# Performance work log

Hardware: AMD Instinct MI355X
Metric: run time of the kernel (lower is better)

## Reference

```python
import math
import jax, jax.numpy as jnp
from jax import lax

D_MODEL = 1024
BATCH = 2
SEQ = 16384
DEPTH = 4

N_META = 16
CHUNK = 64
CONV_K = 4
N_BRANCH = 4
BRANCH_W = D_MODEL // 2

GDN_DK = 128
GDN_DV = 128
GDN_HEADS = BRANCH_W // GDN_DV

M2_HEADDIM = 64
M2_HEADS = BRANCH_W // M2_HEADDIM
M2_GROUPS = 2
M2_HPG = M2_HEADS // M2_GROUPS
M2_DSTATE = 128

HG_DK = 128
HG_HEADS = BRANCH_W // HG_DK
HG_DV = BRANCH_W // HG_HEADS

S5_GROUP = 16
S5_NG = BRANCH_W // S5_GROUP
S5_P = 64

ALPHA = (2 * DEPTH) ** 0.25
BETA_INIT = (8 * DEPTH) ** -0.25
LN_EPS = 1e-5
RMS_EPS = 1e-6

IN_SIZES = (
    3 * BRANCH_W,
    BRANCH_W,
    GDN_HEADS,
    GDN_HEADS,
    BRANCH_W + 2 * M2_GROUPS * M2_DSTATE,
    BRANCH_W,
    M2_HEADS,
    BRANCH_W,
    BRANCH_W,
    BRANCH_W,
    BRANCH_W,
    BRANCH_W,
    BRANCH_W,
    N_BRANCH * D_MODEL,
)
N_IN = sum(IN_SIZES)
IN_OFFSETS = tuple(sum(IN_SIZES[:i + 1]) for i in range(len(IN_SIZES) - 1))


def layer_norm(x, g, b):
    xf = x.astype(jnp.float32)
    mu = jnp.mean(xf, axis=-1, keepdims=True)
    var = jnp.mean(jnp.square(xf - mu), axis=-1, keepdims=True)
    return ((xf - mu) * lax.rsqrt(var + LN_EPS) * g + b).astype(x.dtype)


def rms_norm(t):
    return t * lax.rsqrt(jnp.mean(jnp.square(t), axis=-1, keepdims=True) + RMS_EPS)


def l2_norm(t):
    return t * lax.rsqrt(jnp.sum(jnp.square(t), axis=-1, keepdims=True) + RMS_EPS)


def heads(t, n):
    return t.reshape(t.shape[:-1] + (n, t.shape[-1] // n))


def causal_conv(x, w):
    L = x.shape[1]
    xp = jnp.pad(x, ((0, 0), (CONV_K - 1, 0), (0, 0)))
    out = xp[:, CONV_K - 1:] * w[CONV_K - 1]
    for j in range(CONV_K - 1):
        out = out + xp[:, j:j + L] * w[j]
    return out


def front_pad_chunks(t, pad):
    t = jnp.pad(t, ((0, 0), (pad, 0)) + ((0, 0),) * (t.ndim - 2))
    return t.reshape((t.shape[0], -1, CHUNK) + t.shape[2:])


def causal_mask(strict=False):
    i = jnp.arange(CHUNK)
    return (i[:, None] > i[None, :]) if strict else (i[:, None] >= i[None, :])


def gated_delta_rule(q, k, v, g, beta):
    L = q.shape[1]
    pad = (-L) % CHUNK
    prep = lambda t: jnp.moveaxis(front_pad_chunks(t, pad), 3, 1)
    q, k, v, g, beta = prep(q), prep(k), prep(v), prep(g), prep(beta)
    gc = jnp.cumsum(g, axis=-1)
    decay = jnp.exp(jnp.where(causal_mask(), gc[..., :, None] - gc[..., None, :], -jnp.inf))
    kb = k * beta[..., None]
    a = jnp.where(causal_mask(True), jnp.einsum('bhnid,bhnjd->bhnij', kb, k) * decay, 0.0)
    system = a + jnp.eye(CHUNK, dtype=a.dtype)
    u = lax.linalg.triangular_solve(system, v * beta[..., None], left_side=True, lower=True, unit_diagonal=True)
    w = lax.linalg.triangular_solve(system, kb * jnp.exp(gc)[..., None], left_side=True, lower=True, unit_diagonal=True)
    qk = jnp.einsum('bhnid,bhnjd->bhnij', q, k) * decay
    q_dec = q * jnp.exp(gc)[..., None]
    k_dec = k * jnp.exp(gc[..., -1:] - gc)[..., None]
    g_tot = jnp.exp(gc[..., -1])

    def step(S, inp):
        u_n, w_n, qk_n, qd_n, kd_n, gt_n = inp
        v_new = u_n - jnp.einsum('bhck,bhkv->bhcv', w_n, S)
        o_n = jnp.einsum('bhck,bhkv->bhcv', qd_n, S) + jnp.einsum('bhij,bhjv->bhiv', qk_n, v_new)
        S = S * gt_n[..., None, None] + jnp.einsum('bhck,bhcv->bhkv', kd_n, v_new)
        return S, o_n

    xs = tuple(jnp.moveaxis(t, 2, 0) for t in (u, w, qk, q_dec, k_dec, g_tot))
    S0 = jnp.zeros(q.shape[:2] + (q.shape[-1], v.shape[-1]), jnp.float32)
    _, o = lax.scan(step, S0, xs)
    o = jnp.moveaxis(o, 0, 2)
    o = jnp.moveaxis(o, 1, 3).reshape(o.shape[0], -1, o.shape[1], o.shape[-1])
    return o[:, pad:]


def ssd_chunked(xdt, a, Bm, Cm):
    L = xdt.shape[1]
    pad = (-L) % CHUNK
    X = front_pad_chunks(xdt, pad)
    Bsz, Nc = X.shape[:2]
    X = X.reshape(Bsz, Nc, CHUNK, M2_GROUPS, M2_HPG, M2_HEADDIM)
    Bc = front_pad_chunks(Bm, pad)
    Cc = front_pad_chunks(Cm, pad)
    a_cum = jnp.cumsum(front_pad_chunks(a, pad).reshape(Bsz, Nc, CHUNK, M2_GROUPS, M2_HPG), axis=2)
    diff = a_cum[:, :, :, None] - a_cum[:, :, None, :]
    Lmat = jnp.exp(jnp.where(causal_mask()[:, :, None, None], diff, -jnp.inf))
    CB = jnp.einsum('bnlgs,bnmgs->bnlmg', Cc, Bc)
    y_diag = jnp.einsum('bnlmgk,bnmgkp->bnlgkp', CB[..., None] * Lmat, X)
    decay_states = jnp.exp(a_cum[:, :, -1:] - a_cum)
    states = jnp.einsum('bnlgs,bnlgkp->bngkps', Bc, X * decay_states[..., None])
    chunk_decay = jnp.exp(a_cum[:, :, -1])

    def step(S, inp):
        st, dc = inp
        return S * dc[..., None, None] + st, S

    S0 = jnp.zeros((Bsz, M2_GROUPS, M2_HPG, M2_HEADDIM, M2_DSTATE), jnp.float32)
    _, S_start = lax.scan(step, S0, (jnp.moveaxis(states, 1, 0), jnp.moveaxis(chunk_decay, 1, 0)))
    S_start = jnp.moveaxis(S_start, 0, 1)
    y_off = jnp.einsum('bnlgs,bngkps->bnlgkp', Cc, S_start) * jnp.exp(a_cum)[..., None]
    y = (y_diag + y_off).reshape(Bsz, Nc * CHUNK, M2_HEADS, M2_HEADDIM)
    return y[:, pad:]


def hgrn2_chunked(q, log_f, k, i):
    L = q.shape[1]
    pad = (-L) % CHUNK
    prep = lambda t: jnp.moveaxis(front_pad_chunks(t, pad), 3, 1)
    q, log_f, k, i = prep(q), prep(log_f), prep(k), prep(i)
    Bsz, H, Nc = q.shape[:3]

    def intra(S, inp):
        q_t, f_t, k_t, i_t = inp
        S = S * f_t[..., None] + k_t[..., None] * i_t[..., None, :]
        return S, jnp.einsum('bhnk,bhnkv->bhnv', q_t, S)

    xs = tuple(jnp.moveaxis(t, 3, 0) for t in (q, jnp.exp(log_f), k, i))
    S_loc, o_intra = lax.scan(intra, jnp.zeros((Bsz, H, Nc, HG_DK, HG_DV), jnp.float32), xs)
    o_intra = jnp.moveaxis(o_intra, 0, 3)
    g_cum = jnp.cumsum(log_f, axis=3)
    chunk_decay = jnp.exp(g_cum[:, :, :, -1])

    def inter(S, inp):
        s_loc, dc = inp
        return S * dc[..., None] + s_loc, S

    _, S_start = lax.scan(inter, jnp.zeros((Bsz, H, HG_DK, HG_DV), jnp.float32),
                          (jnp.moveaxis(S_loc, 2, 0), jnp.moveaxis(chunk_decay, 2, 0)))
    S_start = jnp.moveaxis(S_start, 0, 2)
    o = o_intra + jnp.einsum('bhnck,bhnkv->bhncv', q * jnp.exp(g_cum), S_start)
    o = jnp.moveaxis(o, 1, 3).reshape(Bsz, Nc * CHUNK, H, HG_DV)
    return o[:, pad:]


def s5_ssm(u, A_re, A_im, B_re, B_im, C_re, C_im, D, log_dt):
    f = lambda t: t.astype(jnp.float32)
    A_re, A_im, B_re, B_im, C_re, C_im, D = map(f, (A_re, A_im, B_re, B_im, C_re, C_im, D))
    Bsz, L, _ = u.shape
    ug = u.reshape(Bsz, L, S5_NG, S5_GROUP)
    dt = jnp.exp(f(log_dt))[:, None]
    mag = jnp.exp(A_re * dt)
    lam_re, lam_im = mag * jnp.cos(A_im * dt), mag * jnp.sin(A_im * dt)
    den = jnp.square(A_re) + jnp.square(A_im)
    nr, ni = lam_re - 1.0, lam_im
    z_re, z_im = (nr * A_re + ni * A_im) / den, (ni * A_re - nr * A_im) / den
    Bb_re = z_re[..., None] * B_re - z_im[..., None] * B_im
    Bb_im = z_re[..., None] * B_im + z_im[..., None] * B_re
    bu_re = jnp.einsum('gpc,blgc->lbgp', Bb_re, ug)
    bu_im = jnp.einsum('gpc,blgc->lbgp', Bb_im, ug)
    a_re = jnp.broadcast_to(lam_re, (L, 1, S5_NG, S5_P))
    a_im = jnp.broadcast_to(lam_im, (L, 1, S5_NG, S5_P))

    def combine(e1, e2):
        a1r, a1i, b1r, b1i = e1
        a2r, a2i, b2r, b2i = e2
        return (a1r * a2r - a1i * a2i, a1r * a2i + a1i * a2r,
                a2r * b1r - a2i * b1i + b2r, a2r * b1i + a2i * b1r + b2i)

    _, _, x_re, x_im = lax.associative_scan(combine, (a_re, a_im, bu_re, bu_im), axis=0)
    y = jnp.einsum('gcp,lbgp->blgc', C_re, x_re) - jnp.einsum('gcp,lbgp->blgc', C_im, x_im)
    return y.reshape(Bsz, L, BRANCH_W) + D * u


def hybrid_layer(h, w_in, gdn_conv_w, gdn_A_log, gdn_dt_bias, gdn_norm_w,
                 m2_conv_w, m2_conv_b, m2_dt_bias, m2_A_log, m2_D, m2_norm_w,
                 hg_lb, hg_norm_w,
                 s5_A_re, s5_A_im, s5_B_re, s5_B_im, s5_C_re, s5_C_im, s5_D, s5_log_dt,
                 s5_glu_w1, s5_glu_w2, w_branch, w_out, ln_g, ln_b):
    f32 = lambda t: t.astype(jnp.float32)
    Bsz, L, _ = h.shape
    proj = h @ w_in
    (gdn_qkv, gdn_z, gdn_b, gdn_a, m2_xbc, m2_z, m2_dt,
     hg_q, hg_f, hg_i, hg_z, s5_u, s5_z, gates) = jnp.split(proj, IN_OFFSETS, axis=-1)

    qkv = jax.nn.silu(causal_conv(f32(gdn_qkv), f32(gdn_conv_w)))
    q, k, v = jnp.split(qkv, 3, axis=-1)
    q = l2_norm(heads(q, GDN_HEADS)) * GDN_DK ** -0.5
    k = l2_norm(heads(k, GDN_HEADS))
    v = heads(v, GDN_HEADS)
    beta = jax.nn.sigmoid(f32(gdn_b))
    g = -jnp.exp(f32(gdn_A_log)) * jax.nn.softplus(f32(gdn_a) + f32(gdn_dt_bias))
    o_a = gated_delta_rule(q, k, v, g, beta)
    y_a = (rms_norm(o_a) * f32(gdn_norm_w)).reshape(Bsz, L, BRANCH_W) * jax.nn.silu(f32(gdn_z))

    xbc = jax.nn.silu(causal_conv(f32(m2_xbc), f32(m2_conv_w)) + f32(m2_conv_b))
    xs, Bm, Cm = jnp.split(xbc, [BRANCH_W, BRANCH_W + M2_GROUPS * M2_DSTATE], axis=-1)
    xs = heads(xs, M2_HEADS)
    Bm, Cm = heads(Bm, M2_GROUPS), heads(Cm, M2_GROUPS)
    dt = jax.nn.softplus(f32(m2_dt) + f32(m2_dt_bias))
# ... rest of the reference not shown
```

## Files before the change

kernel.hip:

```cpp
#include <hip/hip_runtime.h>
#include <hip/hip_cooperative_groups.h>
#include <cstdio>
namespace cg = cooperative_groups;

typedef unsigned short bfu;
using bf16x8 = __attribute__((ext_vector_type(8))) short;
using f32x4 = __attribute__((ext_vector_type(4))) float;
using u16x4 = __attribute__((ext_vector_type(4))) unsigned short;
using u16x8 = __attribute__((ext_vector_type(8))) unsigned short;
#define DI __device__ __forceinline__
#define MFMA16(a, b, c) __builtin_amdgcn_mfma_f32_16x16x32_bf16((a), (b), (c), 0, 0, 0)

#ifndef PH_MASK
#define PH_MASK 0xFFFFFF
#endif
#ifndef MULTI_LAUNCH
#define MULTI_LAUNCH 0
#endif

constexpr int TR = 32896;
constexpr int NCHK = 257;
constexpr int LBATCH = 16448;
constexpr int LDS_BYTES = 73728;
constexpr int NPL = 18;
// ... 21 lines not shown
constexpr size_t OFF_Z = OFF_BAR + 16384;
constexpr size_t WS_NEEDED = OFF_Z + 33685504;
constexpr size_t OFF_PZ = OFF_P;
constexpr size_t OFF_U2 = OFF_P + 33685504;
constexpr size_t OFF_YS5 = OFF_U2 + 35651584;
constexpr size_t OFF_XLOC = OFF_X;
constexpr size_t OFF_XST = OFF_X + 35651584;

struct Params {
  const float* in[31];
  float* out;
  char* ws;
};

extern __shared__ __attribute__((aligned(16))) char g_smem[];
DI int tid_laundered() { int t = threadIdx.x; asm volatile("" : "+v"(t)); return t; }
DI int bid_laundered() { int b = blockIdx.x; asm volatile("" : "+s"(b)); return b; }
#define TIDX tid_laundered()
#define BIDX bid_laundered()


DI bfu f2bf(float x) { unsigned u = __float_as_uint(x); u += 0x7fffu + ((u >> 16) & 1u); return (bfu)(u >> 16); }
DI float bf2f(bfu b) { return __uint_as_float(((unsigned)b) << 16); }
DI float sigm(float x) { return 1.f / (1.f + __expf(-x)); }
DI float siluf(float x) { return x / (1.f + __expf(-x)); }
DI float softplusf(float x) { return x > 20.f ? x : log1pf(expf(x)); }
DI float wave_sum(float v) {
#pragma unroll
  for (int m = 32; m >= 1; m >>= 1) v += __shfl_xor(v, m);
  return v;
}
DI float wave_scan_incl(float s, int lane) {
#pragma unroll
  for (int d = 1; d < 64; d <<= 1) { float o = __shfl_up(s, d); if (lane >= d) s += o; }
  return s;
}

template <int NREP>
DI void gemm_stage(const bfu* __restrict__ A, int lda, const bfu* __restrict__ Bt, int ldb, int kt, char* buf, int tid) {
#pragma unroll
  for (int i = 0; i < 2; ++i) {
    int b = tid * 16 + i * 4096; int r = b >> 6, c = (b & 63) >> 1;
    __builtin_amdgcn_global_load_lds((const unsigned*)(A + (long)r * lda + kt + c), (unsigned*)(buf + b), 16, 0, 0);
  }
#pragma unroll
  for (int i = 0; i < NREP / 2; ++i) {
    int b = tid * 16 + i * 4096; int r = b >> 6, c = (b & 63) >> 1;
    __builtin_amdgcn_global_load_lds((const unsigned*)(Bt + (long)r * ldb + kt + c), (unsigned*)(buf + 8192 + b), 16, 0, 0);
  }
}
template <int NREP>
DI void gemm_tile(f32x4 (&acc)[4][NREP], const bfu* __restrict__ A, int lda, const bfu* __restrict__ Bt, int ldb, int K) {
  const int tid = TIDX, lane = tid & 63, wid = tid >> 6, wr = wid >> 1, wc = wid & 1, fr = lane & 15, fq = lane >> 4;
  __syncthreads();
  gemm_stage<NREP>(A, lda, Bt, ldb, 0, g_smem, tid);
  int cur = 0;
  for (int kt = 0; kt < K; kt += 32) {
    asm volatile("s_waitcnt vmcnt(0)" ::: "memory");
    __syncthreads();
    if (kt + 32 < K) gemm_stage<NREP>(A, lda, Bt, ldb, kt + 32, g_smem + (cur ^ 1) * 16384, tid);
    const char* SA = g_smem + cur * 16384;
    const char* SB = SA + 8192;
    bf16x8 af[4], bfr[NREP];
#pragma unroll
    for (int m = 0; m < 4; ++m) af[m] = *(const bf16x8*)(SA + (wr * 64 + m * 16 + fr) * 64 + fq * 16);
#pragma unroll
    for (int n = 0; n < NREP; ++n) bfr[n] = *(const bf16x8*)(SB + (wc * (NREP * 16) + n * 16 + fr) * 64 + fq * 16);
#pragma unroll
    for (int m = 0; m < 4; ++m)
#pragma unroll
      for (int n = 0; n < NREP; ++n) acc[m][n] = MFMA16(af[m], bfr[n], acc[m][n]);
    cur ^= 1;
  }
}
template <int NREP>
DI void zero_acc(f32x4 (&acc)[4][NREP]) {
#pragma unroll
  for (int m = 0; m < 4; ++m)
#pragma unroll
    for (int n = 0; n < NREP; ++n) acc[m][n] = f32x4{0.f, 0.f, 0.f, 0.f};
}
#define ACC_FOREACH(NREP_, ...)                                                                \
  {                                                                                              \
    const int lane_ = TIDX & 63, wid_ = TIDX >> 6, wr_ = wid_ >> 1, wc_ = wid_ & 1; \
    const int fr_ = lane_ & 15, fq_ = lane_ >> 4;                                                \
    _Pragma("unroll") for (int m = 0; m < 4; ++m) _Pragma("unroll") for (int n = 0; n < NREP_; ++n) \
        _Pragma("unroll") for (int j = 0; j < 4; ++j) {                                          \
      const int trow = wr_ * 64 + m * 16 + fq_ * 4 + j;                                          \
      const int tcol = wc_ * (NREP_ * 16) + n * 16 + fr_;                                        \
      __VA_ARGS__                                                                                \
    }                                                                                            \
  }

DI void phase_tables(const Params& p) {
  const int gtid = BIDX * 256 + TIDX, gth = gridDim.x * 256;
  float2* LP = (float2*)(p.ws + OFF_LP);
  float2* BB = (float2*)(p.ws + OFF_BB);
  for (int idx = gtid; idx < 4 * 32 * 64; idx += gth) {
    int l = idx >> 11, g = (idx >> 6) & 31;
    float dt = expf(p.in[24][l * 32 + g]);
    float are = p.in[17][idx], aim = p.in[18][idx];
    float e1 = are * dt, a1 = aim * dt;
    for (int d = 0; d <= 16; ++d) {
      float mag = expf((float)d * e1), ang = (float)d * a1;
      LP[(long)idx * 17 + d] = make_float2(mag * cosf(ang), mag * sinf(ang));
    }
    float mag = expf(e1);
    float lre = mag * cosf(a1), lim = mag * sinf(a1);
    float den = are * are + aim * aim;
    float nr = lre - 1.f, ni = lim;
    float zre = (nr * are + ni * aim) / den, zim = (ni * are - nr * aim) / den;
    for (int c = 0; c < 16; ++c) {
      float bre = p.in[19][(long)idx * 16 + c], bim = p.in[20][(long)idx * 16 + c];
      BB[(long)idx * 16 + c] = make_float2(zre * bre - zim * bim, zre * bim + zim * bre);
    }
  }
}

DI void ln_rows(const Params& p, int layer, bool final_) {
  float* h32 = (float*)(p.ws + OFF_H32);
  bfu* h16 = (bfu*)(p.ws + OFF_H16);
  const int lane = TIDX & 63;
  const int gw = BIDX * 4 + (TIDX >> 6), nw = gridDim.x * 4;
  const float* gam = layer < 0 ? p.in[2] : p.in[29] + layer * 1024;
  const float* bet = layer < 0 ? p.in[3] : p.in[30] + layer * 1024;
// ... 77 lines not shown
    float v0 = p.in[15][c], v1 = p.in[15][512 + c], v2 = p.in[15][1024 + c], v3 = p.in[15][1536 + c];
    float mx = fmaxf(fmaxf(v0, v1), fmaxf(v2, v3));
    float e0 = expf(v0 - mx), e1 = expf(v1 - mx), e2 = expf(v2 - mx), e3 = expf(v3 - mx);
    float inv = 1.f / (e0 + e1 + e2 + e3);
    float acc = 0.f;
    if (l >= 1) acc += e1 * inv;
    if (l >= 2) acc += e2 * inv;
    if (l >= 3) acc += e3 * inv;
    lbv[c] = acc;
  }
  const float2* LP = (const float2*)(p.ws + OFF_LP) + (long)l * 32 * 64 * 17;
  const float2* BB = (const float2*)(p.ws + OFF_BB) + (long)l * 32 * 64 * 16;
  const float* cre = p.in[21] + (long)l * 32 * 16 * 64;
  const float* cim = p.in[22] + (long)l * 32 * 16 * 64;
  const float* dd = p.in[23] + l * 512;
  bfu* Ms = (bfu*)(p.ws + OFF_MS);
  bfu* Mc = (bfu*)(p.ws + OFF_MC);
  for (int idx = gtid; idx < 32 * 128 * 256; idx += gth) {
    int g = idx >> 15, pp = (idx >> 8) & 127, kk = idx & 255;
    int s = kk >> 4, c2 = kk & 15, pr = pp & 63;
    float2 lp = LP[((long)g * 64 + pr) * 17 + (15 - s)];
    float2 bb = BB[((long)g * 64 + pr) * 16 + c2];
    float v = pp < 64 ? lp.x * bb.x - lp.y * bb.y : lp.x * bb.y + lp.y * bb.x;
    Ms[idx] = f2bf(v);
  }
  for (int idx = gtid; idx < 32 * 256 * 384; idx += gth) {
    int g = idx / (256 * 384); int rem = idx - g * (256 * 384);
    int o = rem / 384, kk = rem - o * 384;
    int t = o >> 4, c = o & 15;
    float v = 0.f;
    const float* cr = cre + ((long)g * 16 + c) * 64;
    const float* ci = cim + ((long)g * 16 + c) * 64;
    if (kk < 256) {
      int s = kk >> 4, c2 = kk & 15;
      if (t >= s) {
        int d = t - s;
        for (int pr = 0; pr < 64; ++pr) {
          float2 lp = LP[((long)g * 64 + pr) * 17 + d];
          float2 bb = BB[((long)g * 64 + pr) * 16 + c2];
          float ere = lp.x * bb.x - lp.y * bb.y, eim = lp.x * bb.y + lp.y * bb.x;
          v += cr[pr] * ere - ci[pr] * eim;
        }
        if (kk == o) v += dd[g * 16 + c];
      }
    } else {
      int pp = kk - 256, pr = pp & 63;
      float2 lp = LP[((long)g * 64 + pr) * 17 + (t + 1)];
      v = pp < 64 ? cr[pr] * lp.x - ci[pr] * lp.y : -(cr[pr] * lp.y + ci[pr] * lp.x);
    }
    Mc[idx] = f2bf(v);
  }
}

DI void phase_proj(const Params& p, int wrow0, int ncols, int mode, bool with_small, int boff) {
  const bfu* h16 = (const bfu*)(p.ws + OFF_H16);
  const bfu* WT = (const bfu*)(p.ws + OFF_WIN);
  bfu* P = (bfu*)(p.ws + OFF_P);
  bfu* U2 = (bfu*)(p.ws + OFF_U2);
  const int ntn = ncols >> 7;
  const int ntiles = 257 * ntn;
  const int total = ntiles + (with_small ? 257 : 0);
  for (int t = BIDX - boff; t < total; t += gridDim.x - boff) {
    if (t < ntiles) {
      int tm = t / ntn, tn = t - tm * ntn;
      f32x4 acc[4][4];
      zero_acc<4>(acc);
      gemm_tile<4>(acc, h16 + (long)tm * 128 * 1024, 1024, WT + (long)(wrow0 + tn * 128) * 1024, 1024, 1024);
      if (mode == 0) {
        ACC_FOREACH(4, { P[(long)(tm * 128 + trow) * ncols + tn * 128 + tcol] = f2bf(acc[m][n][j]); })
      } else {
        ACC_FOREACH(4, {
          int row = tm * 128 + trow, col = tn * 128 + tcol;
          if (col < 512) { int g = col >> 4, c2 = col & 15; U2[((long)g * 2176 + (row >> 4)) * 256 + (row & 15) * 16 + c2] = f2bf(acc[m][n][j]); }
          else P[(long)row * 512 + (col - 512)] = f2bf(acc[m][n][j]);
        })
      }
    } else {
      int tm = t - ntiles;
      const int lane = TIDX & 63, w = TIDX >> 6, fr = lane & 15, fq = lane >> 4;
      const bfu* WsT = (const bfu*)(p.ws + OFF_WS);
      float* Ps = (float*)(p.ws + OFF_PS);
      f32x4 a0 = {0.f, 0.f, 0.f, 0.f}, a1 = {0.f, 0.f, 0.f, 0.f};
      const bfu* pa0 = h16 + (long)(tm * 128 + w * 32 + fr) * 1024 + fq * 8;
      const bfu* pa1 = pa0 + 16 * 1024;
      const bfu* pb = WsT + fr * 1024 + fq * 8;
      for (int k = 0; k < 1024; k += 32) {
        bf16x8 x0 = *(const bf16x8*)(pa0 + k), x1 = *(const bf16x8*)(pa1 + k), y = *(const bf16x8*)(pb + k);
        a0 = MFMA16(x0, y, a0);
        a1 = MFMA16(x1, y, a1);
      }
#pragma unroll
      for (int j = 0; j < 4; ++j) {
        Ps[(long)(tm * 128 + w * 32 + fq * 4 + j) * 16 + fr] = a0[j];
        Ps[(long)(tm * 128 + w * 32 + 16 + fq * 4 + j) * 16 + fr] = a1[j];
      }
    }
  }
}

DI void copy_z(const Params& p, const bfu* src, int sld, bfu* dst, int pieces_per_row) {
  const int tid = TIDX;
  const int total = 64 * pieces_per_row;
  for (int i = tid; i < total; i += 256) {
    int r = i / pieces_per_row, c = i - r * pieces_per_row;
    *(u16x8*)(dst + (long)r * 512 + c * 8) = *(const u16x8*)(src + (long)r * sld + c * 8);
  }
}
DI void gdn_prep_item(const Params& p, int layer, int item) {
  const int tid = TIDX, lane = tid & 63, w = tid >> 6, fr = lane & 15, fq = lane >> 4;
  const int h = item & 3, cn = item >> 2, n = cn % NCHK;
  const long r0 = (long)cn * 64;
  const bfu* P = (const bfu*)(p.ws + OFF_P);
  const float* Ps = (const float*)(p.ws + OFF_PS);
  bfu* Xb = (bfu*)(p.ws + OFF_X) + (long)item * 36864;
  float* SC = (float*)(p.ws + OFF_SC) + (long)item * 256;
  bfu* rawQ = (bfu*)g_smem;
  bfu* rawK = rawQ + 64 * 136;
  bfu* rawV = rawK + 64 * 136;
  float* aL = (float*)(g_smem + 52224);
  float* sm = (float*)(g_smem + 69632);
  const float* cw = p.in[5] + layer * 4 * 1536;
  copy_z(p, P + r0 * 2048 + 1536 + h * 128, 2048, (bfu*)(p.ws + OFF_Z) + r0 * 512 + h * 128, 16);
  if (w < 3) {
    const int cgp = tid % 48, seg = tid / 48;
    const int which = cgp >> 4, c8 = (cgp & 15) * 8;
    const int col = which * 512 + h * 128 + c8;
    const int t0 = seg * 16;
    u16x8 xr[19];
    const bool nohist = (seg == 0 && n == 0);
#pragma unroll
    for (int i = 0; i < 19; ++i) {
// ... 335 lines not shown
      *(u16x8*)(Qall + t * 136 + k8) = oq;
      if (t >= 16) *(u16x8*)(Qall + (64 + t - 16) * 136 + k8) = oq1;
      if (t >= 32) *(u16x8*)(Qall + (112 + t - 32) * 136 + k8) = oq2;
      if (t >= 48) *(u16x8*)(Qall + (144 + t - 48) * 136 + k8) = oq3;
      *(u16x8*)(Ks + t * 136 + k8) = ok;
    }
#pragma unroll
    for (int c = 0; c < 8; ++c) {
      float Gc = Gb[c];
      u16x4 o;
#pragma unroll
      for (int r = 0; r < 4; ++r) {
        Gc += lf[r][c];
        float zf = bf2f(fr4[r][c]);
        float kk = (1.f - lb[c]) * (1.f / (1.f + expf(zf)));
        o[r] = f2bf(kk * expf(GL[c] - Gc));
      }
      *(u16x4*)(KDTg + (k8 + c) * 64 + t0) = o;
    }
    if (rs == 0) {
#pragma unroll
      for (int c = 0; c < 8; ++c) SC[128 + k8 + c] = expf(GL[c]);
    }
  }
  __syncthreads();
  for (int J = 0; J < 4; ++J) {
    if (J <= w) {
      int rowbase = (J == 0 ? 0 : J == 1 ? 64 : J == 2 ? 112 : 144) + 16 * (w - J);
      f32x4 a = {0.f, 0.f, 0.f, 0.f};
#pragma unroll
      for (int ks = 0; ks < 4; ++ks) {
        bf16x8 af = *(const bf16x8*)(Qall + (rowbase + fr) * 136 + ks * 32 + fq * 8);
        bf16x8 bk = *(const bf16x8*)(Ks + (16 * J + fr) * 136 + ks * 32 + fq * 8);
        a = MFMA16(af, bk, a);
      }
#pragma unroll
      for (int r = 0; r < 4; ++r) {
        int t = 16 * w + fq * 4 + r, s = 16 * J + fr;
        AMg[t * 64 + s] = f2bf((s <= t) ? a[r] : 0.f);
      }
    } else {
#pragma unroll
      for (int r = 0; r < 4; ++r) AMg[(16 * w + fq * 4 + r) * 64 + 16 * J + fr] = 0;
    }
  }
  __syncthreads();
}

struct LinArgs {
  const bfu* kdt; long kdt_cs;
  const bfu* vt; long vt_cs;
  const float* sc; long sc_cs;
  bfu* ss; long ss_cs;
};
struct LinFrags { bf16x8 kf[2][2]; bf16x8 vf[2][2]; f32x4 dv[2]; };
DI void lin_load(LinFrags& f, const LinArgs& e, int n, int w, int fr, int fq) {
#pragma unroll
  for (int a = 0; a < 2; ++a)
#pragma unroll
    for (int ks = 0; ks < 2; ++ks) f.kf[a][ks] = *(const bf16x8*)(e.kdt + n * e.kdt_cs + ((2 * w + a) * 16 + fr) * 64 + ks * 32 + fq * 8);
#pragma unroll
  for (int jv = 0; jv < 2; ++jv)
#pragma unroll
    for (int ks = 0; ks < 2; ++ks) f.vf[jv][ks] = *(const bf16x8*)(e.vt + n * e.vt_cs + (jv * 16 + fr) * 64 + ks * 32 + fq * 8);
#pragma unroll
  for (int a = 0; a < 2; ++a) f.dv[a] = *(const f32x4*)(e.sc + n * e.sc_cs + 128 + (2 * w + a) * 16 + fq * 4);
}
template <int NST>
DI void engine_lin(const LinArgs& e) {
  const int tid = TIDX, lane = tid & 63, w = tid >> 6, fr = lane & 15, fq = lane >> 4;
  f32x4 S[2][2];
#pragma unroll
  for (int a = 0; a < 2; ++a)
#pragma unroll
    for (int jv = 0; jv < 2; ++jv) S[a][jv] = f32x4{0.f, 0.f, 0.f, 0.f};
  LinFrags f[NST];
#pragma unroll
  for (int s = 0; s < NST - 1; ++s) lin_load(f[s], e, s, w, fr, fq);
  for (int n0 = 0; n0 < NCHK; n0 += NST) {
#pragma unroll
    for (int s = 0; s < NST; ++s) {
      const int n = n0 + s;
      if (n < NCHK) {
        int nl = n + NST - 1; if (nl > NCHK - 1) nl = NCHK - 1;
        lin_load(f[(s + NST - 1) % NST], e, nl, w, fr, fq);
        const LinFrags& c = f[s];
#pragma unroll
        for (int a = 0; a < 2; ++a)
#pragma unroll
          for (int jv = 0; jv < 2; ++jv) {
            u16x4 pk = {f2bf(S[a][jv][0]), f2bf(S[a][jv][1]), f2bf(S[a][jv][2]), f2bf(S[a][jv][3])};
            *(u16x4*)(e.ss + n * e.ss_cs + (jv * 16 + fr) * 128 + (2 * w + a) * 16 + fq * 4) = pk;
          }
#pragma unroll
        for (int a = 0; a < 2; ++a) {
#pragma unroll
          for (int jv = 0; jv < 2; ++jv)
#pragma unroll
            for (int r = 0; r < 4; ++r) S[a][jv][r] *= c.dv[a][r];
#pragma unroll
          for (int ks = 0; ks < 2; ++ks)
#pragma unroll
            for (int jv = 0; jv < 2; ++jv) S[a][jv] = MFMA16(c.kf[a][ks], c.vf[jv][ks], S[a][jv]);
        }
      }
    }
  }
}

struct GdnArgs {
  const bfu* w; const bfu* kdt; bfu* ut; long cs;
  const float* sc; long sc_cs;
  bfu* ss; long ss_cs;
};
struct GdnFrags { bf16x8 wf[4]; bf16x8 kf[2][2]; u16x4 v[2]; float dv; };
DI void gdn_load(GdnFrags& f, const GdnArgs& e, int n, int w, int fr, int fq) {
#pragma unroll
  for (int ks = 0; ks < 4; ++ks) f.wf[ks] = *(const bf16x8*)(e.w + n * e.cs + (16 * w + fr) * 128 + ks * 32 + fq * 8);
#pragma unroll
  for (int a = 0; a < 2; ++a)
#pragma unroll
    for (int ks = 0; ks < 2; ++ks) f.kf[a][ks] = *(const bf16x8*)(e.kdt + n * e.cs + ((2 * w + a) * 16 + fr) * 64 + ks * 32 + fq * 8);
#pragma unroll
  for (int jv = 0; jv < 2; ++jv) f.v[jv] = *(const u16x4*)(e.ut + n * e.cs + (jv * 16 + fr) * 64 + 16 * w + fq * 4);
  f.dv = e.sc[n * e.sc_cs + 128];
}
template <int NST>
DI void engine_gdn(const GdnArgs& e) {
  const int tid = TIDX, lane = tid & 63, w = tid >> 6, fr = lane & 15, fq = lane >> 4;
  char* VT = g_smem + 17408;
  f32x4 S[2][2];
#pragma unroll
  for (int a = 0; a < 2; ++a)
#pragma unroll
    for (int jv = 0; jv < 2; ++jv) S[a][jv] = f32x4{0.f, 0.f, 0.f, 0.f};
  GdnFrags f[NST];
#pragma unroll
  for (int s = 0; s < NST - 1; ++s) gdn_load(f[s], e, s, w, fr, fq);
  for (int n0 = 0; n0 < NCHK; n0 += NST) {
#pragma unroll
    for (int s = 0; s < NST; ++s) {
      const int n = n0 + s;
      if (n < NCHK) {
        int nl = n + NST - 1; if (nl > NCHK - 1) nl = NCHK - 1;
        gdn_load(f[(s + NST - 1) % NST], e, nl, w, fr, fq);
        const GdnFrags& c = f[s];
        char* STc = g_smem + (n & 1) * 8704;
#pragma unroll
        for (int a = 0; a < 2; ++a)
#pragma unroll
          for (int jv = 0; jv < 2; ++jv) {
            u16x4 pk = {f2bf(S[a][jv][0]), f2bf(S[a][jv][1]), f2bf(S[a][jv][2]), f2bf(S[a][jv][3])};
            *(u16x4*)(STc + ((jv * 16 + fr) * 136 + (2 * w + a) * 16 + fq * 4) * 2) = pk;
            *(u16x4*)(e.ss + n * e.ss_cs + (jv * 16 + fr) * 128 + (2 * w + a) * 16 + fq * 4) = pk;
          }
        __syncthreads();
        f32x4 av[2] = {f32x4{0.f, 0.f, 0.f, 0.f}, f32x4{0.f, 0.f, 0.f, 0.f}};
// ... 167 lines not shown
      float nre = l16x * sre - l16y * sim + lre;
      float nim = l16x * sim + l16y * sre + lim;
      sre = nre; sim = nim;
    }
    __syncthreads();
    ex[(seg * 16 + p16) * 2] = sre; ex[(seg * 16 + p16) * 2 + 1] = sim;
    __syncthreads();
    float cre = 0.f, cim = 0.f;
    {
      const float mL = expf(e1 * 65.f), aL = a1 * 65.f;
      const float lLx = mL * cosf(aL), lLy = mL * sinf(aL);
      for (int s2 = 0; s2 < seg; ++s2) {
        float ere = ex[(s2 * 16 + p16) * 2], eim = ex[(s2 * 16 + p16) * 2 + 1];
        float nre = lLx * cre - lLy * cim + ere;
        float nim = lLx * cim + lLy * cre + eim;
        cre = nre; cim = nim;
      }
    }
    sre = cre; sim = cim;
#pragma unroll 13
    for (int n = n0; n < n1; ++n) {
      float lre = xl[(long)n * 128 + pr], lim = xl[(long)n * 128 + 64 + pr];
      xs[(long)n * 128 + pr] = f2bf(sre);
      xs[(long)n * 128 + 64 + pr] = f2bf(sim);
      float nre = l16x * sre - l16y * sim + lre;
      float nim = l16x * sim + l16y * sre + lim;
      sre = nre; sim = nim;
    }
  }
}
DI void phase_s5_gemm2(const Params& p) {
  const bfu* U2 = (const bfu*)(p.ws + OFF_U2);
  const bfu* Xst = (const bfu*)(p.ws + OFF_XST);
  const bfu* Mc = (const bfu*)(p.ws + OFF_MC);
  bfu* Ys5 = (bfu*)(p.ws + OFF_YS5);
  for (int t = BIDX; t < 32 * 17 * 2; t += gridDim.x) {
    int g = t / 34, rem = t - g * 34, tm = rem >> 1, tn = rem & 1;
    f32x4 acc[4][4];
    zero_acc<4>(acc);
    const bfu* Bt = Mc + ((long)g * 256 + tn * 128) * 384;
    gemm_tile<4>(acc, U2 + ((long)g * 2176 + tm * 128) * 256, 256, Bt, 384, 256);
    gemm_tile<4>(acc, Xst + ((long)g * 2176 + tm * 128) * 128, 128, Bt + 256, 384, 128);
    ACC_FOREACH(4, {
      int nc = tm * 128 + trow, o = tn * 128 + tcol;
      if (nc < 2056) Ys5[((long)nc * 16 + (o >> 4)) * 512 + g * 16 + (o & 15)] = f2bf(geluf(acc[m][n][j]));
    })
  }
}
DI void phase_glu(const Params& p) {
  const bfu* Ys5 = (const bfu*)(p.ws + OFF_YS5);
  const bfu* Wg = (const bfu*)(p.ws + OFF_WGLU);
  const bfu* Pz = (const bfu*)(p.ws + OFF_PZ);
  bfu* Yd = (bfu*)(p.ws + OFF_Y) + (long)3 * TR * 512;
  for (int t = BIDX; t < 257 * 8; t += gridDim.x) {
    int tm = t >> 3, tn = t & 7;
    f32x4 acc[4][4];
    zero_acc<4>(acc);
    gemm_tile<4>(acc, Ys5 + (long)tm * 128 * 512, 512, Wg + (long)tn * 128 * 512, 512, 512);
    const int lane = TIDX & 63, wid = TIDX >> 6, wr = wid >> 1, wc = wid & 1, fr = lane & 15, fq = lane >> 4;
#pragma unroll
    for (int m = 0; m < 4; ++m)
#pragma unroll
      for (int n = 0; n < 2; ++n)
#pragma unroll
        for (int j = 0; j < 4; ++j) {
          int row = tm * 128 + wr * 64 + m * 16 + fq * 4 + j;
          int oc = tn * 64 + wc * 32 + n * 16 + fr;
          float z = bf2f(Pz[(long)row * 512 + oc]);
          Yd[(long)row * 512 + oc] = f2bf(acc[m][n][j] * sigm(acc[m][n + 2][j]) * siluf(z));
        }
  }
}
DI void phase_gates(const Params& p) {
  const bfu* h16 = (const bfu*)(p.ws + OFF_H16);
  const bfu* WT = (const bfu*)(p.ws + OFF_WIN);
  bfu* G = (bfu*)(p.ws + OFF_P);
  for (int t = BIDX; t < 257 * 32; t += gridDim.x) {
    int tm = t >> 5, tn = t & 31;
    f32x4 acc[4][4];
    zero_acc<4>(acc);
    gemm_tile<4>(acc, h16 + (long)tm * 128 * 1024, 1024, WT + (long)(6656 + tn * 128) * 1024, 1024, 1024);
    ACC_FOREACH(4, { G[(long)(tm * 128 + trow) * 4096 + tn * 128 + tcol] = f2bf(sigm(acc[m][n][j])); })
  }
}
DI void phase_merge(const Params& p) {
  const bfu* WbT = (const bfu*)(p.ws + OFF_WB);
  const bfu* Y = (const bfu*)(p.ws + OFF_Y);
  const bfu* G = (const bfu*)(p.ws + OFF_P);
  bfu* mixed = (bfu*)(p.ws + OFF_H16);
  for (int t = BIDX; t < 257 * 8; t += gridDim.x) {
    int tm = t >> 3, tn = t & 7;
    f32x4 tot[4][4];
    zero_acc<4>(tot);
    for (int b = 0; b < 4; ++b) {
      f32x4 acc[4][4];
      zero_acc<4>(acc);
      gemm_tile<4>(acc, Y + ((long)b * TR + tm * 128) * 512, 512, WbT + (long)(b * 1024 + tn * 128) * 512, 512, 512);
      ACC_FOREACH(4, { tot[m][n][j] += bf2f(G[(long)(tm * 128 + trow) * 4096 + b * 1024 + tn * 128 + tcol]) * acc[m][n][j]; })
    }
    ACC_FOREACH(4, { mixed[(long)(tm * 128 + trow) * 1024 + tn * 128 + tcol] = f2bf(tot[m][n][j]); })
  }
}
DI void phase_out(const Params& p) {
  const bfu* mixed = (const bfu*)(p.ws + OFF_H16);
  const bfu* WoT = (const bfu*)(p.ws + OFF_WO);
  float* h32 = (float*)(p.ws + OFF_H32);
  const float ALPHA = 1.6817928305074290f;
  for (int t = BIDX; t < 257 * 8; t += gridDim.x) {
    int tm = t >> 3, tn = t & 7;
    f32x4 acc[4][4];
    zero_acc<4>(acc);
    gemm_tile<4>(acc, mixed + (long)tm * 128 * 1024, 1024, WoT + (long)tn * 128 * 1024, 1024, 1024);
    ACC_FOREACH(4, {
      long a = (long)(tm * 128 + trow) * 1024 + tn * 128 + tcol;
      h32[a] = ALPHA * h32[a] + acc[m][n][j];
    })
  }
}

DI void run_phase(const Params& p, int ph) {
  if (ph == 0) { phase_tables(p); return; }
  if (ph == NPHASE - 1) { ln_rows(p, 3, true); return; }
  const int layer = (ph - 1) / NPL, sub = (ph - 1) % NPL;
  bfu* Xb = (bfu*)(p.ws + OFF_X);
  float* SC = (float*)(p.ws + OFF_SC);
  bfu* Y = (bfu*)(p.ws + OFF_Y);
  const bfu* Zb = (const bfu*)(p.ws + OFF_Z);
  const int bid = BIDX;
  switch (sub) {
    case 0: ln_rows(p, layer - 1, false); phase_convert(p, layer); break;
    case 1: phase_proj(p, 0, 2048, 0, true, 0); break;
    case 2: for (int it = bid; it < 2056; it += gridDim.x) gdn_prep_item(p, layer, it); break;
    case 3:
      if (bid < 32) {
        int b = bid >> 4, h = (bid >> 2) & 3, sl = bid & 3;
        GdnArgs e;
        bfu* base = Xb + ((long)(b * NCHK) * 4 + h) * 36864;
        e.w = base + 8192; e.kdt = base + 16384; e.ut = base + 24576 + sl * 32 * 64; e.cs = 4 * 36864;
        e.sc = SC + ((long)(b * NCHK) * 4 + h) * 256; e.sc_cs = 4 * 256;
        e.ss = Y + (long)TR * 512 + ((long)(b * NCHK) * 4 + h) * 16384 + sl * 32 * 128; e.ss_cs = 4 * 16384;
        engine_gdn<3>(e);
      } else phase_proj(p, 2048, 1536, 0, false, 32);
      break;
    case 4:
      for (int it = bid; it < 2056; it += gridDim.x) {
        int h = it & 3; long r0 = (long)(it >> 2) * 64;
        const bfu* base = Xb + (long)it * 36864;
        oproj_head128(base, base + 32768, Y + (long)TR * 512 + (long)it * 16384, base + 24576,
                      Zb + r0 * 512 + h * 128, 512, p.in[8] + layer * 128, Y + r0 * 512 + h * 128);
      }
      break;
    case 5: for (int it = bid; it < 1028; it += gridDim.x) ssd_prep_item(p, layer, it); break;
    case 6:
      if (bid < 32) {
        int b = bid >> 4, hd = (bid >> 1) & 7, sl = bid & 1, g = hd >> 2;
        LinArgs e;
        const bfu* base = Xb + (long)(b * NCHK) * 131072;
        e.kdt = base + g * 16384 + 8192; e.kdt_cs = 131072;
        e.vt = base + 32768 + hd * 12288 + 8192 + sl * 32 * 64; e.vt_cs = 131072;
        e.sc = SC + ((long)(b * NCHK) * 8 + hd) * 256; e.sc_cs = 8 * 256;
        e.ss = Y + (long)2 * TR * 512 + ((long)(b * NCHK) * 8 + hd) * 8192 + sl * 32 * 128; e.ss_cs = 8 * 8192;
        engine_lin<4>(e);
      } else phase_proj(p, 3584, 2048, 0, false, 32);
      break;
    case 7:
      for (int it = bid; it < 1028; it += gridDim.x) {
        int g = it & 1; long cn = it >> 1; long r0 = cn * 64;
        oproj_ssd(Xb + cn * 131072, g, SC + cn * 8 * 256, Y + (long)2 * TR * 512 + cn * 8 * 8192,
                  Zb + r0 * 512 + g * 256, p.in[14] + layer * 512 + g * 256, Y + (long)TR * 512 + r0 * 512 + g * 256);
      }
      break;
    case 8: for (int it = bid; it < 2056; it += gridDim.x) hg_prep_item(p, layer, it); break;
    case 9:
      if (bid < 32) {
        int b = bid >> 4, h = (bid >> 2) & 3, sl = bid & 3;
        LinArgs e;
        const bfu* base = Xb + ((long)(b * NCHK) * 4 + h) * 28672;
        e.kdt = base + 8192; e.kdt_cs = 4 * 28672;
        e.vt = base + 20480 + sl * 32 * 64; e.vt_cs = 4 * 28672;
        e.sc = SC + ((long)(b * NCHK) * 4 + h) * 256; e.sc_cs = 4 * 256;
        bfu* ssb = b == 0 ? (Y + (long)3 * TR * 512) : (Xb + (long)2056 * 28672);
        e.ss = ssb + (long)h * 16384 + sl * 32 * 128; e.ss_cs = 4 * 16384;
        engine_lin<4>(e);
      } else phase_proj(p, 5632, 1024, 1, false, 32);
      break;
    case 10:
      for (int it = bid; it < 2056; it += gridDim.x) {
        int h = it & 3; int cn = it >> 2; long r0 = (long)cn * 64;
        int b = cn / NCHK, n = cn - b * NCHK;
        const bfu* base = Xb + (long)it * 28672;
        const bfu* ssb = b == 0 ? (Y + (long)3 * TR * 512) : (Xb + (long)2056 * 28672);
        oproj_head128(base, base + 16384, ssb + ((long)n * 4 + h) * 16384, base + 20480,
                      Zb + r0 * 512 + h * 128, 512, p.in[16] + layer * 128, Y + (long)2 * TR * 512 + r0 * 512 + h * 128);
      }
      break;
    case 11: phase_s5_gemm1(p); break;
    case 12: phase_s5_scan(p, layer); break;
    case 13: phase_s5_gemm2(p); break;
    case 14: phase_glu(p); break;
    case 15: phase_gates(p); break;
    case 16: phase_merge(p); break;
    case 17: phase_out(p); break;
  }
}


#define XB_TMO      128
#define XB_XCNT(j)  (256  + 64 * (j))
#define XB_XSUB(j)  (1280 + 64 * (j))
#define XB_XGEN(j)  (2304 + 64 * (j))
#define XB_TOP      3328
#define XB_TOPGEN   3392
#define XCD_BAR_WORDS 3456
#define XB_SPIN_CAP (1u << 20)
#define LAS __attribute__((address_space(3)))
DI unsigned xb_ld(unsigned* p) { return __hip_atomic_load(p, __ATOMIC_RELAXED, __HIP_MEMORY_SCOPE_AGENT); }
DI unsigned xb_add(unsigned* p, unsigned v) { return __hip_atomic_fetch_add(p, v, __ATOMIC_RELAXED, __HIP_MEMORY_SCOPE_AGENT); }
DI unsigned xb_xcc_id() { return (unsigned)__builtin_amdgcn_s_getreg((3 << 11) | 20) & 0xFu; }
#define XB_SPIN(cond, bar) do { unsigned _sp = 0; while (cond) { __builtin_amdgcn_s_sleep(1); \
    if ((++_sp & 255u) == 0u) { if (xb_ld(&(bar)[XB_TMO])) break; if (_sp > XB_SPIN_CAP) { atomicAdd(&(bar)[XB_TMO], 1u); break; } } } } while (0)
struct XcdBarrier { unsigned* bar; unsigned x; volatile LAS unsigned* st; };
DI XcdBarrier xcd_barrier_post(unsigned* bar, volatile LAS unsigned* st) {
  XcdBarrier b; b.bar = bar; b.x = xb_xcc_id(); b.st = st;
  if (threadIdx.x == 0) (void)xb_add(&bar[XB_XCNT(b.x)], 1u);
  return b;
}
DI void xcd_barrier_complete(unsigned* bar, unsigned x, unsigned& nloc, unsigned& nx) {
  const unsigned G = gridDim.x * gridDim.y * gridDim.z;
  unsigned sum, cnt, mine, sp = 0u;
  for (;;) {
    sum = 0u; cnt = 0u; mine = 0u;
#pragma unroll
    for (unsigned j = 0; j < 16; ++j) { const unsigned c = xb_ld(&bar[XB_XCNT(j)]); sum += c; cnt += (c > 0u) ? 1u : 0u; mine = (j == x) ? c : mine; }
    if (sum == G) break;
    __builtin_amdgcn_s_sleep(1);
    if ((++sp & 255u) == 0u) { if (xb_ld(&bar[XB_TMO])) break; if (sp > XB_SPIN_CAP) { atomicAdd(&bar[XB_TMO], 1u); break; } }
  }
// ... 92 lines not shown
```

Before: 17.24 ms.

## Deepen GEMM prefetch pipeline, swizzle tile order, split linear-scan engines across more blocks

The GEMM inner loop moves from a two-stage double buffer to a four-slot ring with three stages in flight, using partial vmcnt waits so global-to-LDS loads overlap the MFMA work. All projection and output GEMM phases now walk tiles in a grouped, swizzled order (tile_map) meant to improve L2 reuse of the A and B panels; this pads the iteration space and skips out-of-range tiles. The SSD and HGRN2 state-scan engines are split across twice as many blocks, each handling half of the key tiles with a deeper register prefetch, which shortens the serial chunk recurrence. The GDN engine prefetch depth also rises. The costs are more LDS per GEMM block, more registers per scan block, and fewer blocks left for the concurrent projection work.

```diff
diff --git a/kernel.hip b/kernel.hip
--- a/kernel.hip
+++ b/kernel.hip
@@ -97,14 +97,20 @@
 template <int NREP>
 DI void gemm_tile(f32x4 (&acc)[4][NREP], const bfu* __restrict__ A, int lda, const bfu* __restrict__ Bt, int ldb, int K) {
   const int tid = TIDX, lane = tid & 63, wid = tid >> 6, wr = wid >> 1, wc = wid & 1, fr = lane & 15, fq = lane >> 4;
-  __syncthreads();
-  gemm_stage<NREP>(A, lda, Bt, ldb, 0, g_smem, tid);
-  int cur = 0;
-  for (int kt = 0; kt < K; kt += 32) {
-    asm volatile("s_waitcnt vmcnt(0)" ::: "memory");
-    __syncthreads();
-    if (kt + 32 < K) gemm_stage<NREP>(A, lda, Bt, ldb, kt + 32, g_smem + (cur ^ 1) * 16384, tid);
-    const char* SA = g_smem + cur * 16384;
+  constexpr int GL = 2 + NREP / 2;
+  const int nk = K >> 5;
+  __syncthreads();
+#pragma unroll
+  for (int s = 0; s < 3; ++s)
+    if (s < nk) gemm_stage<NREP>(A, lda, Bt, ldb, s * 32, g_smem + s * 16384, tid);
+  for (int i = 0; i < nk; ++i) {
+    const int younger = nk - 1 - i;
+    if (younger >= 2) asm volatile("s_waitcnt vmcnt(%0)" ::"n"(2 * GL) : "memory");
+    else if (younger == 1) asm volatile("s_waitcnt vmcnt(%0)" ::"n"(GL) : "memory");
+    else asm volatile("s_waitcnt vmcnt(0)" ::: "memory");
+    __builtin_amdgcn_s_barrier();
+    if (i + 3 < nk) gemm_stage<NREP>(A, lda, Bt, ldb, (i + 3) * 32, g_smem + ((i + 3) & 3) * 16384, tid);
+    const char* SA = g_smem + (i & 3) * 16384;
     const char* SB = SA + 8192;
     bf16x8 af[4], bfr[NREP];
 #pragma unroll
@@ -115,7 +121,6 @@
     for (int m = 0; m < 4; ++m)
 #pragma unroll
       for (int n = 0; n < NREP; ++n) acc[m][n] = MFMA16(af[m], bfr[n], acc[m][n]);
-    cur ^= 1;
   }
 }
 template <int NREP>
@@ -299,17 +304,24 @@
   }
 }
 
+DI bool tile_map(int v, int ntn, int& tm, int& tn) {
+  const int x = v & 7, j = v >> 3, sidx = j >> 5, within = j & 31, ntng = ntn >> 2;
+  const int gq = sidx / ntng, tng = sidx - gq * ntng;
+  tm = (gq * 8 + x) * 8 + (within >> 2);
+  tn = tng * 4 + (within & 3);
+  return tm < 257;
+}
 DI void phase_proj(const Params& p, int wrow0, int ncols, int mode, bool with_small, int boff) {
   const bfu* h16 = (const bfu*)(p.ws + OFF_H16);
   const bfu* WT = (const bfu*)(p.ws + OFF_WIN);
   bfu* P = (bfu*)(p.ws + OFF_P);
   bfu* U2 = (bfu*)(p.ws + OFF_U2);
   const int ntn = ncols >> 7;
-  const int ntiles = 257 * ntn;
-  const int total = ntiles + (with_small ? 257 : 0);
-  for (int t = BIDX - boff; t < total; t += gridDim.x - boff) {
-    if (t < ntiles) {
-      int tm = t / ntn, tn = t - tm * ntn;
+  const int G = gridDim.x - boff;
+  for (int v = BIDX - boff; v < 320 * ntn; v += G) {
+    int tm, tn;
+    if (!tile_map(v, ntn, tm, tn)) continue;
+    {
       f32x4 acc[4][4];
       zero_acc<4>(acc);
       gemm_tile<4>(acc, h16 + (long)tm * 128 * 1024, 1024, WT + (long)(wrow0 + tn * 128) * 1024, 1024, 1024);
@@ -322,8 +334,10 @@
           else P[(long)row * 512 + (col - 512)] = f2bf(acc[m][n][j]);
         })
       }
-    } else {
-      int tm = t - ntiles;
+    }
+  }
+  if (with_small) for (int tm = BIDX - boff; tm < 257; tm += G) {
+    {
       const int lane = TIDX & 63, w = TIDX >> 6, fr = lane & 15, fq = lane >> 4;
       const bfu* WsT = (const bfu*)(p.ws + OFF_WS);
       float* Ps = (float*)(p.ws + OFF_PS);
@@ -765,28 +779,24 @@
   const bfu* vt; long vt_cs;
   const float* sc; long sc_cs;
   bfu* ss; long ss_cs;
+  int kt0;
 };
-struct LinFrags { bf16x8 kf[2][2]; bf16x8 vf[2][2]; f32x4 dv[2]; };
+struct LinFrags { bf16x8 kf[2]; bf16x8 vf[2][2]; f32x4 dv; };
 DI void lin_load(LinFrags& f, const LinArgs& e, int n, int w, int fr, int fq) {
 #pragma unroll
-  for (int a = 0; a < 2; ++a)
-#pragma unroll
-    for (int ks = 0; ks < 2; ++ks) f.kf[a][ks] = *(const bf16x8*)(e.kdt + n * e.kdt_cs + ((2 * w + a) * 16 + fr) * 64 + ks * 32 + fq * 8);
+  for (int ks = 0; ks < 2; ++ks) f.kf[ks] = *(const bf16x8*)(e.kdt + n * e.kdt_cs + ((e.kt0 + w) * 16 + fr) * 64 + ks * 32 + fq * 8);
 #pragma unroll
   for (int jv = 0; jv < 2; ++jv)
 #pragma unroll
     for (int ks = 0; ks < 2; ++ks) f.vf[jv][ks] = *(const bf16x8*)(e.vt + n * e.vt_cs + (jv * 16 + fr) * 64 + ks * 32 + fq * 8);
-#pragma unroll
-  for (int a = 0; a < 2; ++a) f.dv[a] = *(const f32x4*)(e.sc + n * e.sc_cs + 128 + (2 * w + a) * 16 + fq * 4);
+  f.dv = *(const f32x4*)(e.sc + n * e.sc_cs + 128 + (e.kt0 + w) * 16 + fq * 4);
 }
 template <int NST>
 DI void engine_lin(const LinArgs& e) {
   const int tid = TIDX, lane = tid & 63, w = tid >> 6, fr = lane & 15, fq = lane >> 4;
-  f32x4 S[2][2];
-#pragma unroll
-  for (int a = 0; a < 2; ++a)
-#pragma unroll
-    for (int jv = 0; jv < 2; ++jv) S[a][jv] = f32x4{0.f, 0.f, 0.f, 0.f};
+  f32x4 S[2];
+#pragma unroll
+  for (int jv = 0; jv < 2; ++jv) S[jv] = f32x4{0.f, 0.f, 0.f, 0.f};
   LinFrags f[NST];
 #pragma unroll
   for (int s = 0; s < NST - 1; ++s) lin_load(f[s], e, s, w, fr, fq);
@@ -799,23 +809,18 @@
         lin_load(f[(s + NST - 1) % NST], e, nl, w, fr, fq);
         const LinFrags& c = f[s];
 #pragma unroll
-        for (int a = 0; a < 2; ++a)
-#pragma unroll
-          for (int jv = 0; jv < 2; ++jv) {
-            u16x4 pk = {f2bf(S[a][jv][0]), f2bf(S[a][jv][1]), f2bf(S[a][jv][2]), f2bf(S[a][jv][3])};
-            *(u16x4*)(e.ss + n * e.ss_cs + (jv * 16 + fr) * 128 + (2 * w + a) * 16 + fq * 4) = pk;
-          }
-#pragma unroll
-        for (int a = 0; a < 2; ++a) {
-#pragma unroll
-          for (int jv = 0; jv < 2; ++jv)
-#pragma unroll
-            for (int r = 0; r < 4; ++r) S[a][jv][r] *= c.dv[a][r];
-#pragma unroll
-          for (int ks = 0; ks < 2; ++ks)
-#pragma unroll
-            for (int jv = 0; jv < 2; ++jv) S[a][jv] = MFMA16(c.kf[a][ks], c.vf[jv][ks], S[a][jv]);
+        for (int jv = 0; jv < 2; ++jv) {
+          u16x4 pk = {f2bf(S[jv][0]), f2bf(S[jv][1]), f2bf(S[jv][2]), f2bf(S[jv][3])};
+          *(u16x4*)(e.ss + n * e.ss_cs + (jv * 16 + fr) * 128 + (e.kt0 + w) * 16 + fq * 4) = pk;
         }
+#pragma unroll
+        for (int jv = 0; jv < 2; ++jv)
+#pragma unroll
+          for (int r = 0; r < 4; ++r) S[jv][r] *= c.dv[r];
+#pragma unroll
+        for (int ks = 0; ks < 2; ++ks)
+#pragma unroll
+          for (int jv = 0; jv < 2; ++jv) S[jv] = MFMA16(c.kf[ks], c.vf[jv][ks], S[jv]);
       }
     }
   }
@@ -1089,8 +1094,9 @@
   const bfu* Wg = (const bfu*)(p.ws + OFF_WGLU);
   const bfu* Pz = (const bfu*)(p.ws + OFF_PZ);
   bfu* Yd = (bfu*)(p.ws + OFF_Y) + (long)3 * TR * 512;
-  for (int t = BIDX; t < 257 * 8; t += gridDim.x) {
-    int tm = t >> 3, tn = t & 7;
+  for (int v = BIDX; v < 320 * 8; v += gridDim.x) {
+    int tm, tn;
+    if (!tile_map(v, 8, tm, tn)) continue;
     f32x4 acc[4][4];
     zero_acc<4>(acc);
     gemm_tile<4>(acc, Ys5 + (long)tm * 128 * 512, 512, Wg + (long)tn * 128 * 512, 512, 512);
@@ -1112,8 +1118,9 @@
   const bfu* h16 = (const bfu*)(p.ws + OFF_H16);
   const bfu* WT = (const bfu*)(p.ws + OFF_WIN);
   bfu* G = (bfu*)(p.ws + OFF_P);
-  for (int t = BIDX; t < 257 * 32; t += gridDim.x) {
-    int tm = t >> 5, tn = t & 31;
+  for (int v = BIDX; v < 320 * 32; v += gridDim.x) {
+    int tm, tn;
+    if (!tile_map(v, 32, tm, tn)) continue;
     f32x4 acc[4][4];
     zero_acc<4>(acc);
     gemm_tile<4>(acc, h16 + (long)tm * 128 * 1024, 1024, WT + (long)(6656 + tn * 128) * 1024, 1024, 1024);
@@ -1125,8 +1132,9 @@
   const bfu* Y = (const bfu*)(p.ws + OFF_Y);
   const bfu* G = (const bfu*)(p.ws + OFF_P);
   bfu* mixed = (bfu*)(p.ws + OFF_H16);
-  for (int t = BIDX; t < 257 * 8; t += gridDim.x) {
-    int tm = t >> 3, tn = t & 7;
+  for (int v = BIDX; v < 320 * 8; v += gridDim.x) {
+    int tm, tn;
+    if (!tile_map(v, 8, tm, tn)) continue;
     f32x4 tot[4][4];
     zero_acc<4>(tot);
     for (int b = 0; b < 4; ++b) {
@@ -1143,8 +1151,9 @@
   const bfu* WoT = (const bfu*)(p.ws + OFF_WO);
   float* h32 = (float*)(p.ws + OFF_H32);
   const float ALPHA = 1.6817928305074290f;
-  for (int t = BIDX; t < 257 * 8; t += gridDim.x) {
-    int tm = t >> 3, tn = t & 7;
+  for (int v = BIDX; v < 320 * 8; v += gridDim.x) {
+    int tm, tn;
+    if (!tile_map(v, 8, tm, tn)) continue;
     f32x4 acc[4][4];
     zero_acc<4>(acc);
     gemm_tile<4>(acc, mixed + (long)tm * 128 * 1024, 1024, WoT + (long)tn * 128 * 1024, 1024, 1024);
@@ -1176,7 +1185,7 @@
         e.w = base + 8192; e.kdt = base + 16384; e.ut = base + 24576 + sl * 32 * 64; e.cs = 4 * 36864;
         e.sc = SC + ((long)(b * NCHK) * 4 + h) * 256; e.sc_cs = 4 * 256;
         e.ss = Y + (long)TR * 512 + ((long)(b * NCHK) * 4 + h) * 16384 + sl * 32 * 128; e.ss_cs = 4 * 16384;
-        engine_gdn<3>(e);
+        engine_gdn<4>(e);
       } else phase_proj(p, 2048, 1536, 0, false, 32);
       break;
     case 4:
@@ -1189,16 +1198,17 @@
       break;
     case 5: for (int it = bid; it < 1028; it += gridDim.x) ssd_prep_item(p, layer, it); break;
     case 6:
-      if (bid < 32) {
-        int b = bid >> 4, hd = (bid >> 1) & 7, sl = bid & 1, g = hd >> 2;
+      if (bid < 64) {
+        int b = bid >> 5, hd = (bid >> 2) & 7, sl = (bid >> 1) & 1, kh = bid & 1, g = hd >> 2;
         LinArgs e;
         const bfu* base = Xb + (long)(b * NCHK) * 131072;
         e.kdt = base + g * 16384 + 8192; e.kdt_cs = 131072;
         e.vt = base + 32768 + hd * 12288 + 8192 + sl * 32 * 64; e.vt_cs = 131072;
         e.sc = SC + ((long)(b * NCHK) * 8 + hd) * 256; e.sc_cs = 8 * 256;
         e.ss = Y + (long)2 * TR * 512 + ((long)(b * NCHK) * 8 + hd) * 8192 + sl * 32 * 128; e.ss_cs = 8 * 8192;
-        engine_lin<4>(e);
-      } else phase_proj(p, 3584, 2048, 0, false, 32);
+        e.kt0 = kh * 4;
+        engine_lin<7>(e);
+      } else phase_proj(p, 3584, 2048, 0, false, 64);
       break;
     case 7:
       for (int it = bid; it < 1028; it += gridDim.x) {
@@ -1209,8 +1219,8 @@
       break;
     case 8: for (int it = bid; it < 2056; it += gridDim.x) hg_prep_item(p, layer, it); break;
     case 9:
-      if (bid < 32) {
-        int b = bid >> 4, h = (bid >> 2) & 3, sl = bid & 3;
+      if (bid < 64) {
+        int b = bid >> 5, h = (bid >> 3) & 3, sl = (bid >> 1) & 3, kh = bid & 1;
         LinArgs e;
         const bfu* base = Xb + ((long)(b * NCHK) * 4 + h) * 28672;
         e.kdt = base + 8192; e.kdt_cs = 4 * 28672;
@@ -1218,8 +1228,9 @@
         e.sc = SC + ((long)(b * NCHK) * 4 + h) * 256; e.sc_cs = 4 * 256;
         bfu* ssb = b == 0 ? (Y + (long)3 * TR * 512) : (Xb + (long)2056 * 28672);
         e.ss = ssb + (long)h * 16384 + sl * 32 * 128; e.ss_cs = 4 * 16384;
-        engine_lin<4>(e);
-      } else phase_proj(p, 5632, 1024, 1, false, 32);
+        e.kt0 = kh * 4;
+        engine_lin<7>(e);
+      } else phase_proj(p, 5632, 1024, 1, false, 64);
       break;
     case 10:
       for (int it = bid; it < 2056; it += gridDim.x) {
```

New measurement: 16.20 ms. -6.0%, faster.
